# Kernel optimization log

Measured on AMD Instinct MI355X. Metric: run time of the kernel, lower is better.

## Reference

```python
"""One inference step (DEPTH layers) of a hybrid causal decoder with parallel gated branches.

Layer (pre-RMSNorm, plain residual adds):
  h  = x + 1/2 * SwiGLU_1(RMSNorm(x))                       # macaron half-step FFN (before mixing)
  u  = RMSNorm(h)                                           # shared normalised input of all mixers
  [B | C | V | Z | Gc | Gp] = u @ w_in                      # single combined input projection
  conv branch  : y_c = (B * conv3(C * V)) @ w_conv_out      # depthwise causal width-3 conv
  pool branch  : per group g (windows 2,4,8,16): trailing mean over k_g positions minus token,
                 per-group linear map 256->512, concat -> D_MODEL, per-channel scale
  merge        : m = sigmoid(Gc) * y_c + sigmoid(Gp) * y_p ; h = h + m @ w_o
  h  = h + 1/2 * SwiGLU_2(RMSNorm(h))                       # macaron half-step FFN (after mixing)
Final RMSNorm. 16 learned meta tokens are prepended to prompt sequences and dropped from y_prompt.

Inputs:
  x_prompt   (BATCH, SEQ, D_MODEL)          prompt tokens at positions 16..SEQ+15
  x_sample   (DEC_BATCH, DEC_SEQ, D_MODEL)  sample tokens at positions PAST_LEN..PAST_LEN+DEC_SEQ-1
  state_conv (DEPTH, DEC_BATCH, CONV_W-1, D_CONV)   last 2 pre-conv rows (C*V)
  state_pool (DEPTH, DEC_BATCH, MAX_WIN-1, D_POOL)  last 15 pooling-input rows (Z)
  weights (leading DEPTH axis for per-layer weights)
Output tuple:
  (y_prompt (BATCH, SEQ, D_MODEL),
   y_sample (DEC_BATCH, DEC_SEQ, D_MODEL),
   new_conv_prompt (DEPTH, BATCH, CONV_W-1, D_CONV),
   new_pool_prompt (DEPTH, BATCH, MAX_WIN-1, D_POOL),
   new_conv_sample (DEPTH, DEC_BATCH, CONV_W-1, D_CONV),
   new_pool_sample (DEPTH, DEC_BATCH, MAX_WIN-1, D_POOL))
"""
import jax, jax.numpy as jnp
from jax import lax

D_MODEL = 2048
BATCH = 4
SEQ = 2048
DEPTH = 1
DEC_BATCH = 128
DEC_SEQ = 8
PAST_LEN = 16384

N_META = 16
D_CONV = D_MODEL
CONV_W = 3
D_POOL = D_MODEL // 2
POOL_WINDOWS = (2, 4, 8, 16)
N_POOL_GROUPS = len(POOL_WINDOWS)
POOL_GROUP = D_POOL // N_POOL_GROUPS
POOL_OUT_GROUP = D_MODEL // N_POOL_GROUPS
MAX_WIN = max(POOL_WINDOWS)
D_FF = ((8 * D_MODEL // 3 + 255) // 256) * 256
D_IN = 3 * D_CONV + D_POOL + 2 * D_MODEL
SPLITS = (D_CONV, 2 * D_CONV, 3 * D_CONV, 3 * D_CONV + D_POOL, 3 * D_CONV + D_POOL + D_MODEL)
EPS = 1e-6


def _rmsnorm(x, g):
    xf = x.astype(jnp.float32)
    r = lax.rsqrt(jnp.mean(xf * xf, axis=-1, keepdims=True) + EPS)
    return (xf * r).astype(x.dtype) * g


def _swiglu(x, wg, wu, wd):
    return (jax.nn.silu(x @ wg) * (x @ wu)) @ wd


def _short_conv(z, buf, w):
    L = z.shape[1]
    zp = jnp.concatenate([buf.astype(z.dtype), z], axis=1)
    y = w[0] * zp[:, 0:L]
    for k in range(1, CONV_W):
        y = y + w[k] * zp[:, k:k + L]
    return y, zp[:, -(CONV_W - 1):]


def _multiscale_pool(z, buf, pos):
    L = z.shape[1]
    P = MAX_WIN - 1
    zp = jnp.concatenate([buf.astype(z.dtype), z], axis=1)
    cs = jnp.cumsum(zp.astype(jnp.float32), axis=1)
    cs = jnp.concatenate([jnp.zeros_like(cs[:, :1]), cs], axis=1)
    outs = []
    for g, k in enumerate(POOL_WINDOWS):
        c0, c1 = g * POOL_GROUP, (g + 1) * POOL_GROUP
        s = cs[:, P + 1:P + 1 + L, c0:c1] - cs[:, P + 1 - k:P + 1 - k + L, c0:c1]
        cnt = jnp.minimum(k, pos + 1).astype(jnp.float32)[None, :, None]
        outs.append(s / cnt - z[:, :, c0:c1].astype(jnp.float32))
    pooled = jnp.stack(outs, axis=2).astype(z.dtype)
    return pooled, zp[:, -P:]


def _layer(x, conv_buf, pool_buf, pos, norm_ffn1, w1g, w1u, w1d, norm_mix, w_in, conv_w,
           w_conv_out, w_pool_group, pool_scale, w_o, norm_ffn2, w2g, w2u, w2d):
    b, L, _ = x.shape
    h = x + 0.5 * _swiglu(_rmsnorm(x, norm_ffn1), w1g, w1u, w1d)
    u = _rmsnorm(h, norm_mix)
    proj = u @ w_in
    b_gate, c_gate, v, z_pool, g_conv, g_pool = jnp.split(proj, SPLITS, axis=-1)
    conv_y, conv_state = _short_conv(c_gate * v, conv_buf, conv_w)
    y_conv = (b_gate * conv_y) @ w_conv_out
    pooled, pool_state = _multiscale_pool(z_pool, pool_buf, pos)
    y_pool = jnp.einsum('blgc,gcd->blgd', pooled, w_pool_group).reshape(b, L, D_MODEL) * pool_scale
    merged = jax.nn.sigmoid(g_conv) * y_conv + jax.nn.sigmoid(g_pool) * y_pool
    h = h + merged @ w_o
    h = h + 0.5 * _swiglu(_rmsnorm(h, norm_ffn2), w2g, w2u, w2d)
    return h, conv_state, pool_state


def setup_inputs(seed: int = 0) -> dict:
    key = jax.random.key(seed)
    ks = jax.random.split(key, 24)
    f32 = jnp.float32

    def nrm(k, shape, fan_in):
        return jax.random.normal(k, shape, f32) * (fan_in ** -0.5)

    def gain(k, shape):
        return 1.0 + 0.02 * jax.random.normal(k, shape, f32)

    return {
        "x_prompt": jax.random.normal(ks[0], (BATCH, SEQ, D_MODEL), f32),
        "x_sample": jax.random.normal(ks[1], (DEC_BATCH, DEC_SEQ, D_MODEL), f32),
        "state_conv": jax.random.normal(ks[2], (DEPTH, DEC_BATCH, CONV_W - 1, D_CONV), f32),
        "state_pool": jax.random.normal(ks[3], (DEPTH, DEC_BATCH, MAX_WIN - 1, D_POOL), f32),
        "meta_tokens": jax.random.normal(ks[4], (N_META, D_MODEL), f32),
        "norm_ffn1": gain(ks[5], (DEPTH, D_MODEL)),
        "w_ffn1_gate": nrm(ks[6], (DEPTH, D_MODEL, D_FF), D_MODEL),
        "w_ffn1_up": nrm(ks[7], (DEPTH, D_MODEL, D_FF), D_MODEL),
        "w_ffn1_down": nrm(ks[8], (DEPTH, D_FF, D_MODEL), D_FF),
        "norm_mix": gain(ks[9], (DEPTH, D_MODEL)),
        "w_in": nrm(ks[10], (DEPTH, D_MODEL, D_IN), D_MODEL),
        "conv_w": nrm(ks[11], (DEPTH, CONV_W, D_CONV), CONV_W),
        "w_conv_out": nrm(ks[12], (DEPTH, D_CONV, D_MODEL), D_CONV),
        "w_pool_group": nrm(ks[13], (DEPTH, N_POOL_GROUPS, POOL_GROUP, POOL_OUT_GROUP), POOL_GROUP),
        "pool_scale": gain(ks[14], (DEPTH, D_MODEL)),
        "w_o": nrm(ks[15], (DEPTH, D_MODEL, D_MODEL), D_MODEL),
        "norm_ffn2": gain(ks[16], (DEPTH, D_MODEL)),
        "w_ffn2_gate": nrm(ks[17], (DEPTH, D_MODEL, D_FF), D_MODEL),
        "w_ffn2_up": nrm(ks[18], (DEPTH, D_MODEL, D_FF), D_MODEL),
        "w_ffn2_down": nrm(ks[19], (DEPTH, D_FF, D_MODEL), D_FF),
        "norm_final": gain(ks[20], (D_MODEL,)),
    }


def reference(x_prompt, x_sample, state_conv, state_pool, meta_tokens, norm_ffn1, w_ffn1_gate,
              w_ffn1_up, w_ffn1_down, norm_mix, w_in, conv_w, w_conv_out, w_pool_group,
              pool_scale, w_o, norm_ffn2, w_ffn2_gate, w_ffn2_up, w_ffn2_down, norm_final):
    meta = jnp.broadcast_to(meta_tokens.astype(x_prompt.dtype)[None], (BATCH, N_META, D_MODEL))
    hp = jnp.concatenate([meta, x_prompt], axis=1)
    pos_p = jnp.arange(N_META + SEQ, dtype=jnp.int32)
    pos_s = PAST_LEN + jnp.arange(DEC_SEQ, dtype=jnp.int32)
    hs = x_sample
    conv_p, pool_p, conv_s, pool_s = [], [], [], []
    for l in range(DEPTH):
        lw = (norm_ffn1[l], w_ffn1_gate[l], w_ffn1_up[l], w_ffn1_down[l], norm_mix[l], w_in[l],
              conv_w[l], w_conv_out[l], w_pool_group[l], pool_scale[l], w_o[l], norm_ffn2[l],
              w_ffn2_gate[l], w_ffn2_up[l], w_ffn2_down[l])
        zbuf_c = jnp.zeros((BATCH, CONV_W - 1, D_CONV), hp.dtype)
        zbuf_p = jnp.zeros((BATCH, MAX_WIN - 1, D_POOL), hp.dtype)
        hp, cp, pp = _layer(hp, zbuf_c, zbuf_p, pos_p, *lw)
        hs, cs_, ps_ = _layer(hs, state_conv[l], state_pool[l], pos_s, *lw)
        conv_p.append(cp)
        pool_p.append(pp)
        conv_s.append(cs_)
        pool_s.append(ps_)
    y_prompt = _rmsnorm(hp[:, N_META:], norm_final)
    y_sample = _rmsnorm(hs, norm_final)
    new_conv_prompt = jnp.stack(conv_p, axis=0)
    new_pool_prompt = jnp.stack(pool_p, axis=0)
    new_conv_sample = jnp.stack(conv_s, axis=0)
    new_pool_sample = jnp.stack(pool_s, axis=0)
    return (y_prompt, y_sample, new_conv_prompt, new_pool_prompt, new_conv_sample, new_pool_sample)
```

## Files before the change

kernel.hip:

```cpp
#include <hip/hip_runtime.h>
#include <hip/hip_cooperative_groups.h>
#include <cstdio>
#include <cstdint>
namespace cg = cooperative_groups;

namespace pg8 {
#define PG8_LAS __attribute__((address_space(3)))
typedef unsigned short bf16_t;
typedef short bf16x8 __attribute__((ext_vector_type(8)));
typedef float f32x4 __attribute__((ext_vector_type(4)));
typedef unsigned u32x4 __attribute__((ext_vector_type(4)));
constexpr int BM = 256, BK = 64, HALF = 128, HTB = HALF * BK * 2  , STAGE_BYTES = 8 * HTB, NXCD = 8, WGM = 8;

__host__ __device__ __forceinline__ int lds_byte(int r, int c) { const int st = (r >> 4) * 2 + (c >> 5), rr = r & 15, cc = c & 31, ob = rr * 64 + cc * 2; return st * 1024 + (ob ^ (((ob >> 9) & 1) << 5)); }
__host__ __device__ __forceinline__ void stage_rc(int b, int& R, int& C) { const int st = b / 1024, sb = b % 1024, swz = sb ^ (((sb >> 9) & 1) << 5); R = (st >> 1) * 16 + swz / 64; C = (st & 1) * 32 + (swz % 64) / 2; }
__host__ __device__ __forceinline__ int perm32(int rho) { const int n = rho >> 4, i = rho & 15; return 8 * (i >> 2) + 4 * n + (i & 3); }

struct Unit { int pm, pn, kt0, nkt, slab; };
struct Gemm { const bf16_t* A; const bf16_t* Bt; int M, N, K, lda, ldb, agrp; };
__device__ __forceinline__ size_t acolb(const Gemm& g, const Unit& u) { return g.agrp ? (size_t)((u.pn >> 1) * 256) * 2 : (size_t)0; }

struct StaticOrder {
    int nM, nN, nwg, G, c, nt;
    __host__ __device__ void init(int M, int N, int K, int G_, int c_) { nM = M / BM; nN = N / BM; nwg = nM * nN; G = G_; c = c_; nt = K / BK; }
    __host__ __device__ bool next(int i, Unit& u) const {
        const long L = (long)i * G + c; if (L >= nwg) return false;
        int wgid = (int)L; { const int q = nwg / NXCD, r = nwg % NXCD, xcd = wgid % NXCD, off = wgid / NXCD; wgid = (xcd < r ? xcd * (q + 1) : r * (q + 1) + (xcd - r) * q) + off; }
        const int nig = WGM * nN, gid = wgid / nig, fm = gid * WGM, gsz = (nM - fm) < WGM ? (nM - fm) : WGM;
        u.pm = fm + ((wgid % nig) % gsz); u.pn = (wgid % nig) / gsz; u.kt0 = 0; u.nkt = nt; u.slab = -1; return true;
    }
    __device__ __forceinline__ void a_ready(const Unit&) const {}
    __device__ __forceinline__ void done(const Unit&) const {}
};
struct TailOrder {
    int c, nt;
    __host__ __device__ void init(int K, int c_) { c = c_; nt = K / BK; }
    __host__ __device__ bool next(int i, Unit& u) const {
        if (i == 0) { const int x = c & 7, idx = c >> 3; u.pm = 4 * x + (idx >> 3); u.pn = idx & 7; u.kt0 = 0; u.nkt = nt; u.slab = -1; return true; }
        if (i == 1 && c < 240) { const int j = c / 6, ch = c - 6 * j, np = nt >> 1, base = np / 6, rem = np % 6, p0 = ch * base + (ch < rem ? ch : rem), pc = base + (ch < rem ? 1 : 0);
            u.pm = 32 + (j >> 3); u.pn = j & 7; u.kt0 = 2 * p0; u.nkt = 2 * pc; u.slab = c; return true; }
        return false;
    }
    __device__ __forceinline__ void a_ready(const Unit&) const {}
    __device__ __forceinline__ void done(const Unit&) const {}
};

__device__ __forceinline__ unsigned cvt_pk_bf16(float lo, float hi) { unsigned r; asm volatile("v_cvt_pk_bf16_f32 %0, %1, %2" : "=v"(r) : "v"(lo), "v"(hi)); return r; }
__device__ __forceinline__ float bf_lo(unsigned w) { return __uint_as_float(w << 16); }
__device__ __forceinline__ float bf_hi(unsigned w) { return __uint_as_float(w & 0xffff0000u); }
__device__ __forceinline__ float sigmoidf_(float x) { return __builtin_amdgcn_rcpf(1.0f + __builtin_amdgcn_exp2f(-1.4426950408889634f * x)); }
__device__ __forceinline__ u32x4 pack8(const f32x4& a, const f32x4& b) { u32x4 w; w.x = cvt_pk_bf16(a[0], a[1]); w.y = cvt_pk_bf16(a[2], a[3]); w.z = cvt_pk_bf16(b[0], b[1]); w.w = cvt_pk_bf16(b[2], b[3]); return w; }
__device__ __forceinline__ void unpack8(const u32x4& w, f32x4& a, f32x4& b) { a = (f32x4){bf_lo(w.x), bf_hi(w.x), bf_lo(w.y), bf_hi(w.y)}; b = (f32x4){bf_lo(w.z), bf_hi(w.z), bf_lo(w.w), bf_hi(w.w)}; }

struct EpiSwiglu {
    static constexpr bool PERM = true, AFTER_DRAIN = false;
    bf16_t* O; int ldc;
    __device__ __forceinline__ void operator()(const f32x4 (&acc)[2][2][4][2], const Unit& u, int wr, int wc, int fr, int fq) const {
        const int row0 = u.pm * BM + wr * 64 + fr, col0 = u.pn * HALF + wc * 32 + 8 * fq;
#pragma unroll
        for (int ai = 0; ai < 2; ++ai)
#pragma unroll
            for (int m = 0; m < 4; ++m) {
                f32x4 v[2];
#pragma unroll
                for (int n = 0; n < 2; ++n) { const f32x4 gt = acc[ai][0][m][n], up = acc[ai][1][m][n];
#pragma unroll
                    for (int e = 0; e < 4; ++e) v[n][e] = gt[e] * sigmoidf_(gt[e]) * up[e]; }
                *(u32x4*)(O + (size_t)(row0 + ai * HALF + m * 16) * ldc + col0) = pack8(v[0], v[1]);
            }
    }
};
struct EpiResid {
    static constexpr bool PERM = false, AFTER_DRAIN = false;
    float* H; int ldc; float s; float* SL;
    __device__ __forceinline__ void operator()(const f32x4 (&acc)[2][2][4][2], const Unit& u, int wr, int wc, int fr, int fq) const {
        if (u.slab >= 0) {
            float* base = SL + (size_t)u.slab * (BM * BM) + (size_t)(wr * 64 + fr) * BM + wc * 32 + 4 * fq;
#pragma unroll
            for (int ai = 0; ai < 2; ++ai)
#pragma unroll
                for (int m = 0; m < 4; ++m)
#pragma unroll
                    for (int bj = 0; bj < 2; ++bj)
#pragma unroll
                        for (int n = 0; n < 2; ++n) *(f32x4*)(base + (size_t)(ai * HALF + m * 16) * BM + bj * HALF + n * 16) = acc[ai][bj][m][n];
            return;
        }
        const int row0 = u.pm * BM + wr * 64 + fr, col0 = u.pn * BM + wc * 32 + 4 * fq;
#pragma unroll
        for (int ai = 0; ai < 2; ++ai)
#pragma unroll
            for (int m = 0; m < 4; ++m) { float* rowp = H + (size_t)(row0 + ai * HALF + m * 16) * ldc + col0;
#pragma unroll
                for (int bj = 0; bj < 2; ++bj)
#pragma unroll
                    for (int n = 0; n < 2; ++n) { f32x4* p = (f32x4*)(rowp + bj * HALF + n * 16); const f32x4 h = *p; *p = h + acc[ai][bj][m][n] * s; }
                if (m & 1) asm volatile("" ::: "memory"); }
    }
};
struct EpiProj {
    static constexpr bool PERM = true, AFTER_DRAIN = false;
    bf16_t *BG, *CV, *Z, *SGC, *SGP;
    __device__ __forceinline__ void operator()(const f32x4 (&acc)[2][2][4][2], const Unit& u, int wr, int wc, int fr, int fq) const {
        const int row0 = u.pm * BM + wr * 64 + fr, pn = u.pn;
        if (pn >= 8 && pn < 24) {
            const int col0 = (pn - 8) * HALF + wc * 32 + 8 * fq;
#pragma unroll
            for (int ai = 0; ai < 2; ++ai)
#pragma unroll
                for (int m = 0; m < 4; ++m)
                    *(u32x4*)(CV + (size_t)(row0 + ai * HALF + m * 16) * 2048 + col0) = pack8(acc[ai][0][m][0] * acc[ai][1][m][0], acc[ai][0][m][1] * acc[ai][1][m][1]);
        } else {
            bf16_t* base; int ld, ct; bool sg;
            if (pn < 8) { base = BG; ld = 2048; ct = pn; sg = false; }
            else if (pn < 28) { base = Z; ld = 1024; ct = pn - 24; sg = false; }
            else if (pn < 36) { base = SGC; ld = 2048; ct = pn - 28; sg = true; }
            else { base = SGP; ld = 2048; ct = pn - 36; sg = true; }
            const int col0 = ct * BM + wc * 32 + 8 * fq;
#pragma unroll
            for (int ai = 0; ai < 2; ++ai)
#pragma unroll
                for (int m = 0; m < 4; ++m) { bf16_t* rowp = base + (size_t)(row0 + ai * HALF + m * 16) * ld + col0;
#pragma unroll
                    for (int bj = 0; bj < 2; ++bj) { f32x4 v0 = acc[ai][bj][m][0], v1 = acc[ai][bj][m][1];
                        if (sg) {
#pragma unroll
                            for (int e = 0; e < 4; ++e) { v0[e] = sigmoidf_(v0[e]); v1[e] = sigmoidf_(v1[e]); } }
                        *(u32x4*)(rowp + bj * HALF) = pack8(v0, v1); } }
        }
    }
};
struct EpiPool {
    static constexpr bool PERM = true, AFTER_DRAIN = false;
    bf16_t* SGP; const float* ps;
    __device__ __forceinline__ void operator()(const f32x4 (&acc)[2][2][4][2], const Unit& u, int wr, int wc, int fr, int fq) const {
        const int row0 = u.pm * BM + wr * 64 + fr, col0 = u.pn * BM + wc * 32 + 8 * fq;
#pragma unroll
        for (int ai = 0; ai < 2; ++ai)
#pragma unroll
            for (int m = 0; m < 4; ++m) { bf16_t* rowp = SGP + (size_t)(row0 + ai * HALF + m * 16) * 2048 + col0;
#pragma unroll
                for (int bj = 0; bj < 2; ++bj) { u32x4* p = (u32x4*)(rowp + bj * HALF); f32x4 g0, g1; unpack8(*p, g0, g1);
                    const f32x4 s0 = *(const f32x4*)(ps + col0 + bj * HALF), s1 = *(const f32x4*)(ps + col0 + bj * HALF + 4);
                    *p = pack8(g0 * s0 * acc[ai][bj][m][0], g1 * s1 * acc[ai][bj][m][1]); }
                asm volatile("" ::: "memory"); }
    }
};
struct EpiMerge {
    static constexpr bool PERM = true, AFTER_DRAIN = false;
    bf16_t* SGC; const bf16_t* MP;
    __device__ __forceinline__ void operator()(const f32x4 (&acc)[2][2][4][2], const Unit& u, int wr, int wc, int fr, int fq) const {
        const int row0 = u.pm * BM + wr * 64 + fr, col0 = u.pn * BM + wc * 32 + 8 * fq;
#pragma unroll
        for (int ai = 0; ai < 2; ++ai)
#pragma unroll
            for (int m = 0; m < 4; ++m) { const size_t off = (size_t)(row0 + ai * HALF + m * 16) * 2048 + col0;
#pragma unroll
                for (int bj = 0; bj < 2; ++bj) { u32x4* p = (u32x4*)(SGC + off + bj * HALF); f32x4 g0, g1, q0, q1; unpack8(*p, g0, g1); unpack8(*(const u32x4*)(MP + off + bj * HALF), q0, q1);
                    *p = pack8(g0 * acc[ai][bj][m][0] + q0, g1 * acc[ai][bj][m][1] + q1); }
                if (m & 1) asm volatile("" ::: "memory"); }
    }
};

template <class Epi, class Sched, bool ALIGN_EPI = false, bool SP2 = false>
__device__ __forceinline__ void gemm_phase(PG8_LAS unsigned char* lds, const Gemm g, const Sched& S, const Epi& E) {
    int tid_ = threadIdx.x; asm volatile("" : "+v"(tid_));
    const int tid = tid_, wid = __builtin_amdgcn_readfirstlane(tid >> 6), lane = tid & 63, wr = wid >> 2, wc = wid & 3, fr = lane & 15, fq = lane >> 4;

    unsigned voffA[2], voffB[2];
#pragma unroll
    for (int i = 0; i < 2; ++i) { int R, C; stage_rc(tid * 16 + i * 8192, R, C); const int Rb = Epi::PERM ? ((R & ~31) + perm32(R & 31)) : R;
        voffA[i] = (unsigned)(R * g.lda + C) * 2u; voffB[i] = (unsigned)(Rb * g.ldb + C) * 2u; }
    const size_t kstep = (size_t)(BK * 2);
    const size_t hstepA = (size_t)HALF * g.lda * 2, hstepB = (size_t)HALF * g.ldb * 2;
    const size_t tstepA = 2 * hstepA, tstepB = 2 * hstepB;
    const unsigned ldsw = (unsigned)wid * 1024u;
    const int aoff = lds_byte(wr * 64 + fr, fq * 8), boff = lds_byte(wc * 32 + fr, fq * 8);
#define PG8_SA(b, h) (((b) * 2 + (h)) * HTB)
#define PG8_SB(b, h) ((4 + (b) * 2 + (h)) * HTB)
// ... 109 lines not shown
constexpr int MS_ROWS = DECB * DECS;
constexpr int MREAL = MP_ROWS + MS_ROWS;
constexpr int MPAD = 9472;
constexpr float EPS = 1e-6f;
constexpr int NWAVES = 8;

constexpr size_t O_YP = 0, O_YS = O_YP + (size_t)NB * SEQ * DM, O_NCP = O_YS + (size_t)MS_ROWS * DM, O_NPP = O_NCP + (size_t)NB * 2 * DM,
                 O_NCS = O_NPP + (size_t)NB * 15 * DPOOL, O_NPS = O_NCS + (size_t)DECB * 2 * DM, O_END = O_NPS + (size_t)DECB * 15 * DPOOL;

constexpr size_t MiB = 1u << 20;
constexpr size_t WS_W1GU = 1 * MiB;
constexpr size_t WS_W1D = WS_W1GU + 44 * MiB;
constexpr size_t WS_WIN = WS_W1D + 22 * MiB;
constexpr size_t WS_WCO = WS_WIN + 44 * MiB;
constexpr size_t WS_WPG = WS_WCO + 8 * MiB;
constexpr size_t WS_WO = WS_WPG + 1 * MiB;
constexpr size_t WS_W2GU = WS_WO + 8 * MiB;
constexpr size_t WS_W2D = WS_W2GU + 44 * MiB;
constexpr size_t WS_H = WS_W2D + 22 * MiB;
constexpr size_t WS_R = WS_H + 74 * MiB;
constexpr size_t WS_BG = WS_R, WS_CV = WS_R + 37 * MiB, WS_SGC = WS_R + 74 * MiB, WS_SGP = WS_R + 111 * MiB, WS_Z = WS_R + 148 * MiB, WS_PL = WS_Z + 19 * MiB;
constexpr size_t WS_XN1 = WS_SGP;
constexpr size_t WS_END = WS_PL + 19 * MiB;
static_assert((size_t)MPAD * DFF * 2 <= 111 * MiB, "ACT fits below XN1");

#define GAS __attribute__((address_space(1)))
#define LAS __attribute__((address_space(3)))
typedef unsigned short bf16;
typedef unsigned v4u __attribute__((ext_vector_type(4)));
typedef float f32x4 __attribute__((ext_vector_type(4)));
#define LDS_WAIT() asm volatile("s_waitcnt lgkmcnt(0)" ::: "memory")
constexpr int LDS_BYTES = 147456;

struct Args {
    const float *x_prompt, *x_sample, *state_conv, *state_pool, *meta, *norm_ffn1, *w1g, *w1u, *w1d, *norm_mix, *w_in, *conv_w, *w_conv_out, *w_pool, *pool_scale, *w_o, *norm_ffn2, *w2g, *w2u, *w2d, *norm_final;
    float* out; unsigned char* ws;
};

__device__ __forceinline__ unsigned pk2(float lo, float hi) { return pg8::cvt_pk_bf16(lo, hi); }
__device__ __forceinline__ float wave_sum(float v) {
#pragma unroll
    for (int o = 1; o < 64; o <<= 1) v += __shfl_xor(v, o);
    return v;
}
__device__ __forceinline__ const float* src_row(const Args& a, int r) {
    if (r < MP_ROWS) { const int b = r / LP, t = r - b * LP; return t < NMETA ? a.meta + (size_t)t * DM : a.x_prompt + ((size_t)b * SEQ + (t - NMETA)) * DM; }
    if (r < MREAL) return a.x_sample + (size_t)(r - MP_ROWS) * DM;
    return nullptr;
}
__device__ __forceinline__ void p0_transpose_item(const float* W, int N, bf16* WT, int K, int k0, int n0, int drow0, LAS float* scr, int lane) {
    const int lr = lane >> 4, lc = (lane & 15) * 4;
    f32x4 v[16];
#pragma unroll
    for (int i = 0; i < 16; ++i) v[i] = *(const f32x4*)(W + (size_t)(k0 + 4 * i + lr) * N + n0 + lc);
#pragma unroll
    for (int i = 0; i < 16; ++i) { LAS float* s = scr + (4 * i + lr) * 65 + lc; s[0] = v[i].x; s[1] = v[i].y; s[2] = v[i].z; s[3] = v[i].w; }
    LDS_WAIT(); asm volatile("" ::: "memory");
    const int c = lane & 7;
#pragma unroll
    for (int j = 0; j < 8; ++j) { const int n = (lane >> 3) + 8 * j; const LAS float* s = scr + (8 * c) * 65 + n;
        v4u o; o.x = pk2(s[0 * 65], s[1 * 65]); o.y = pk2(s[2 * 65], s[3 * 65]); o.z = pk2(s[4 * 65], s[5 * 65]); o.w = pk2(s[6 * 65], s[7 * 65]);
        *(v4u*)(WT + (size_t)(drow0 + n) * K + k0 + 8 * c) = o; }
    LDS_WAIT(); asm volatile("" ::: "memory");
}
__device__ __forceinline__ bool p0_job(int& r, const float* W, int K, int N, bf16* WT, int kind, int roff, LAS float* scr, int lane) {
    const int nb = N / 64, items = (K / 64) * nb;
    if (r >= items) { r -= items; return false; }
    const int kb = r / nb, n0 = (r % nb) * 64;
    int d;
    if (kind == 0) d = roff + n0;
    else if (kind == 1) d = (n0 >> 7) * 256 + (n0 & 127);
    else if (kind == 2) d = (n0 >> 7) * 256 + 128 + (n0 & 127);
    else { if (n0 < 2048 || n0 >= 6144) d = n0; else if (n0 < 4096) { const int j = n0 - 2048; d = 2048 + (j >> 7) * 256 + (j & 127); } else { const int j = n0 - 4096; d = 2048 + (j >> 7) * 256 + 128 + (j & 127); } }
    p0_transpose_item(W, N, WT, K, kb * 64, n0, d, scr, lane);
    return true;
}
__device__ __forceinline__ f32x4 slab_sum(const float* SL, int m, int j, int lane) {
    const float* p = SL + (size_t)(((m >> 8) - 32) * 8 + j) * 6 * 65536 + (size_t)(m & 255) * 256 + 4 * lane;
    f32x4 a = *(const f32x4*)p;
#pragma unroll
    for (int ch = 1; ch < 6; ++ch) a += *(const f32x4*)(p + (size_t)ch * 65536);
    return a;
}
__device__ __forceinline__ void rms_row_bf16(const float* xrow, const float* g, bf16* orow, float* hcopy, int lane, const float* SL = nullptr, float sc = 0.f, int m = 0) {
    f32x4 v[8]; float s = 0.f;
    if (xrow) {
        if (SL && m >= 8192) {
            hcopy = (float*)xrow;
#pragma unroll
            for (int j = 0; j < 8; ++j) { v[j] = ((const f32x4*)xrow)[lane + 64 * j] + slab_sum(SL, m, j, lane) * sc; s += (v[j].x * v[j].x + v[j].y * v[j].y) + (v[j].z * v[j].z + v[j].w * v[j].w); }
        } else {
#pragma unroll
        for (int j = 0; j < 8; ++j) { v[j] = ((const f32x4*)xrow)[lane + 64 * j]; s += (v[j].x * v[j].x + v[j].y * v[j].y) + (v[j].z * v[j].z + v[j].w * v[j].w); }
        }
    } else {
#pragma unroll
        for (int j = 0; j < 8; ++j) v[j] = (f32x4){0.f, 0.f, 0.f, 0.f};
    }
    const float r = 1.0f / sqrtf(wave_sum(s) * (1.0f / DM) + EPS);
#pragma unroll
    for (int j = 0; j < 8; ++j) {
        if (hcopy) ((f32x4*)hcopy)[lane + 64 * j] = v[j];
        const f32x4 gg = ((const f32x4*)g)[lane + 64 * j];
        const unsigned lo = pk2(v[j].x * r * gg.x, v[j].y * r * gg.y), hi = pk2(v[j].z * r * gg.z, v[j].w * r * gg.w);
        ((unsigned long long*)orow)[lane + 64 * j] = (unsigned long long)lo | ((unsigned long long)hi << 32);
    }
}
__device__ __forceinline__ void load8_bf16(const bf16* p, float (&o)[8]) { const v4u w = *(const v4u*)p; o[0] = pg8::bf_lo(w.x); o[1] = pg8::bf_hi(w.x); o[2] = pg8::bf_lo(w.y); o[3] = pg8::bf_hi(w.y); o[4] = pg8::bf_lo(w.z); o[5] = pg8::bf_hi(w.z); o[6] = pg8::bf_lo(w.w); o[7] = pg8::bf_hi(w.w); }
__device__ __forceinline__ void load8_f32(const float* p, float (&o)[8]) { const f32x4 a = ((const f32x4*)p)[0], b = ((const f32x4*)p)[1]; o[0] = a.x; o[1] = a.y; o[2] = a.z; o[3] = a.w; o[4] = b.x; o[5] = b.y; o[6] = b.z; o[7] = b.w; }
__device__ __forceinline__ void store8_f32(float* p, const float (&o)[8]) { ((f32x4*)p)[0] = (f32x4){o[0], o[1], o[2], o[3]}; ((f32x4*)p)[1] = (f32x4){o[4], o[5], o[6], o[7]}; }


#define XB_TMO      128
#define XB_XCNT(j)  (256  + 64 * (j))
#define XB_XSUB(j)  (1280 + 64 * (j))
#define XB_XGEN(j)  (2304 + 64 * (j))
#define XB_TOP      3328
#define XB_TOPGEN   3392
#define XCD_BAR_WORDS 3456
#define XB_SPIN_CAP (1u << 18)

__device__ __forceinline__ unsigned xb_ld(unsigned* p)              { return __hip_atomic_load(p, __ATOMIC_RELAXED, __HIP_MEMORY_SCOPE_AGENT); }
__device__ __forceinline__ unsigned xb_add(unsigned* p, unsigned v) { return __hip_atomic_fetch_add(p, v, __ATOMIC_RELAXED, __HIP_MEMORY_SCOPE_AGENT); }
__device__ __forceinline__ unsigned xb_xcc_id() { return (unsigned)__builtin_amdgcn_s_getreg((3 << 11) | 20) & 0xFu; }
#define XB_SPIN(cond, bar) do { unsigned _sp = 0; while (cond) { __builtin_amdgcn_s_sleep(1); \
    if ((++_sp & 255u) == 0u) { if (xb_ld(&(bar)[XB_TMO])) break; if (_sp > XB_SPIN_CAP) { atomicAdd(&(bar)[XB_TMO], 1u); break; } } } } while (0)

struct XcdBarrier {
    unsigned* bar; unsigned x;
    volatile LAS unsigned* st;
};

__device__ __forceinline__ XcdBarrier xcd_barrier_post(unsigned* bar, volatile LAS unsigned* st) {
    XcdBarrier b; b.bar = bar; b.x = xb_xcc_id(); b.st = st;
    if (threadIdx.x == 0) (void)xb_add(&bar[XB_XCNT(b.x)], 1u);
    return b;
}
__device__ __forceinline__ void xcd_barrier_complete(unsigned* bar, unsigned x, unsigned& nloc, unsigned& nx) {
    const unsigned G = gridDim.x * gridDim.y * gridDim.z;
    unsigned sum, cnt, mine, sp = 0u;
    for (;;) {
        sum = 0u; cnt = 0u; mine = 0u;
#pragma unroll
        for (unsigned j = 0; j < 16; ++j) { const unsigned c = xb_ld(&bar[XB_XCNT(j)]); sum += c; cnt += (c > 0u) ? 1u : 0u; mine = (j == x) ? c : mine; }
        if (sum == G) break;
        __builtin_amdgcn_s_sleep(1);
        if ((++sp & 255u) == 0u) { if (xb_ld(&bar[XB_TMO])) break; if (sp > XB_SPIN_CAP) { atomicAdd(&bar[XB_TMO], 1u); break; } }
    }
    nloc = mine > 0u ? mine : 1u; nx = cnt > 0u ? cnt : 1u;
}

__device__ __forceinline__ void xcd_barrier(const XcdBarrier& b) {
    asm volatile("s_waitcnt vmcnt(0)" ::: "memory");
    __syncthreads();
    if (threadIdx.x == 0) {
        unsigned* bar = b.bar;
        __builtin_amdgcn_s_waitcnt(0);
        unsigned nloc = b.st[0], nx = b.st[1];
        if (nloc == 0u) { xcd_barrier_complete(bar, b.x, nloc, nx); b.st[0] = nloc; b.st[1] = nx; }
        const unsigned old = xb_add(&bar[XB_XSUB(b.x)], 1u);
        const unsigned gen = old / nloc;
        if (old + 1u == (gen + 1u) * nloc) {
            __builtin_amdgcn_fence(__ATOMIC_RELEASE, "agent");
            asm volatile("s_waitcnt vmcnt(0)" ::: "memory");
            const unsigned og = xb_add(&bar[XB_TOP], 1u);
            const unsigned tg = og / nx;
            if (og + 1u == (tg + 1u) * nx) xb_add(&bar[XB_TOPGEN], 1u);
            else XB_SPIN(xb_ld(&bar[XB_TOPGEN]) == tg, bar);
            __builtin_amdgcn_fence(__ATOMIC_ACQUIRE, "agent");
            xb_add(&bar[XB_XGEN(b.x)], 1u);
            asm volatile("s_waitcnt vmcnt(0)" ::: "memory");
        } else {
            XB_SPIN(xb_ld(&bar[XB_XGEN(b.x)]) == gen, bar);
            __builtin_amdgcn_fence(__ATOMIC_ACQUIRE, "agent");
            asm volatile("s_waitcnt vmcnt(0)" ::: "memory");
        }
    }
    __syncthreads();
}

__global__ void __launch_bounds__(NWAVES * 64) fwd_megakernel(Args a) {
    extern __shared__ __attribute__((aligned(16))) unsigned char lds_raw[];
    cg::grid_group grid = cg::this_grid();
    LAS unsigned char* lds = (LAS unsigned char*)lds_raw;
    const int tid = threadIdx.x, lane = tid & 63, wave = __builtin_amdgcn_readfirstlane(tid >> 6);
    const int G = gridDim.x, bx = blockIdx.x;
    const int gw = bx * NWAVES + wave, NGW = G * NWAVES;
    unsigned char* ws = a.ws;
    bf16 *W1GU = (bf16*)(ws + WS_W1GU), *W1D = (bf16*)(ws + WS_W1D), *WIN = (bf16*)(ws + WS_WIN), *WCO = (bf16*)(ws + WS_WCO), *WPG = (bf16*)(ws + WS_WPG), *WO = (bf16*)(ws + WS_WO),
         *W2GU = (bf16*)(ws + WS_W2GU), *W2D = (bf16*)(ws + WS_W2D);
    float* H = (float*)(ws + WS_H);
    bf16 *ACT = (bf16*)(ws + WS_R), *BG = (bf16*)(ws + WS_BG), *CV = (bf16*)(ws + WS_CV), *SGC = (bf16*)(ws + WS_SGC), *SGP = (bf16*)(ws + WS_SGP), *Z = (bf16*)(ws + WS_Z), *PL = (bf16*)(ws + WS_PL);
    bf16 *XN1 = (bf16*)(ws + WS_XN1), *XN = (bf16*)(ws + WS_W1GU);
    float* SLAB = (float*)(ws + WS_SGP);
    volatile LAS unsigned* MISC = (volatile LAS unsigned*)(lds + LDS_BYTES - 128);
    if (tid < 32) MISC[tid] = 0u;
    unsigned* barw = (unsigned*)ws;
    if (bx == 0) for (int i = tid; i < XCD_BAR_WORDS; i += NWAVES * 64) __hip_atomic_store(barw + i, 0u, __ATOMIC_RELAXED, __HIP_MEMORY_SCOPE_AGENT);
    __syncthreads();

    {
        LAS float* scr = (LAS float*)(lds + wave * 16640);
        constexpr int IT_GU = (DM / 64) * (DFF / 64), IT_D = (DFF / 64) * (DM / 64), IT_IN = (DM / 64) * (DIN / 64), IT_SQ = (DM / 64) * (DM / 64), IT_PG = (256 / 64) * (512 / 64);
        constexpr int NITEMS = 4 * IT_GU + 2 * IT_D + IT_IN + 2 * IT_SQ + 4 * IT_PG;
        for (int it = gw; it < NITEMS; it += NGW) {
            int r = it;
            if (p0_job(r, a.w1g, DM, DFF, W1GU, 1, 0, scr, lane)) continue;
            if (p0_job(r, a.w1u, DM, DFF, W1GU, 2, 0, scr, lane)) continue;
            if (p0_job(r, a.w1d, DFF, DM, W1D, 0, 0, scr, lane)) continue;
            if (p0_job(r, a.w_in, DM, DIN, WIN, 3, 0, scr, lane)) continue;
            if (p0_job(r, a.w_conv_out, DM, DM, WCO, 0, 0, scr, lane)) continue;
            if (p0_job(r, a.w_o, DM, DM, WO, 0, 0, scr, lane)) continue;
            if (p0_job(r, a.w2g, DM, DFF, W2GU, 1, 0, scr, lane)) continue;
            if (p0_job(r, a.w2u, DM, DFF, W2GU, 2, 0, scr, lane)) continue;
            if (p0_job(r, a.w2d, DFF, DM, W2D, 0, 0, scr, lane)) continue;
            if (p0_job(r, a.w_pool + 0 * 256 * 512, 256, 512, WPG, 0, 0, scr, lane)) continue;
            if (p0_job(r, a.w_pool + 1 * 256 * 512, 256, 512, WPG, 0, 512, scr, lane)) continue;
            if (p0_job(r, a.w_pool + 2 * 256 * 512, 256, 512, WPG, 0, 1024, scr, lane)) continue;
            p0_job(r, a.w_pool + 3 * 256 * 512, 256, 512, WPG, 0, 1536, scr, lane);
        }
        for (int m = gw; m < MPAD; m += NGW) rms_row_bf16(src_row(a, m), a.norm_ffn1, XN1 + (size_t)m * DM, H + (size_t)m * DM, lane);
    }
    grid.sync();
    const XcdBarrier bar = xcd_barrier_post(barw, MISC + 8);

    {
        pg8::Gemm g{XN1, W1GU, MPAD, 2 * DFF, DM, DM, DM, 0}; pg8::StaticOrder S; S.init(MPAD, 2 * DFF, DM, G, bx);
        pg8::EpiSwiglu E{ACT, DFF};
        pg8::gemm_phase<pg8::EpiSwiglu, pg8::StaticOrder, true, true>(lds, g, S, E);
    }
    xcd_barrier(bar);
    {
        pg8::Gemm g{ACT, W1D, MPAD, DM, DFF, DFF, DFF, 0}; pg8::TailOrder S; S.init(DFF, bx);
        pg8::EpiResid E{H, DM, 0.5f, SLAB};
        pg8::gemm_phase<pg8::EpiResid, pg8::TailOrder, true, true>(lds, g, S, E);
    }
    xcd_barrier(bar);
    for (int m = gw; m < MPAD; m += NGW) rms_row_bf16(H + (size_t)m * DM, a.norm_mix, XN + (size_t)m * DM, nullptr, lane, SLAB, 0.5f, m);
    xcd_barrier(bar);
    {
        pg8::Gemm g{XN, WIN, MPAD, DIN, DM, DM, DM, 0}; pg8::StaticOrder S; S.init(MPAD, DIN, DM, G, bx);
        pg8::EpiProj E{BG, CV, Z, SGC, SGP};
        pg8::gemm_phase<pg8::EpiProj, pg8::StaticOrder, true, true>(lds, g, S, E);
    }
    xcd_barrier(bar);
    for (int m = gw; m < MREAL; m += NGW) {
        const bool smp = m >= MP_ROWS;
        int sq, t, L;
        if (smp) { sq = (m - MP_ROWS) >> 3; t = (m - MP_ROWS) & 7; L = DECS; } else { sq = m / LP; t = m - sq * LP; L = LP; }
        const float* sc = a.state_conv + (size_t)sq * 2 * DM;
        const float* sp = a.state_pool + (size_t)sq * 15 * DPOOL;
        float* ncv = (t >= L - 2) ? (smp ? a.out + O_NCS + ((size_t)sq * 2 + (t - (L - 2))) * DM : a.out + O_NCP + ((size_t)sq * 2 + (t - (L - 2))) * DM) : nullptr;
#pragma unroll 1
        for (int j = 0; j < 4; ++j) {
            const int col = 512 * j + 8 * lane;
            float c0[8], c1[8], c2[8], bg[8], w0[8], w1[8], w2[8], o[8];
            load8_bf16(CV + (size_t)m * DM + col, c2);
            if (t >= 1) load8_bf16(CV + (size_t)(m - 1) * DM + col, c1); else if (smp) load8_f32(sc + (size_t)1 * DM + col, c1); else {
#pragma unroll
                for (int e = 0; e < 8; ++e) c1[e] = 0.f; }
            if (t >= 2) load8_bf16(CV + (size_t)(m - 2) * DM + col, c0); else if (smp) load8_f32(sc + (size_t)t * DM + col, c0); else {
#pragma unroll
                for (int e = 0; e < 8; ++e) c0[e] = 0.f; }
            load8_bf16(BG + (size_t)m * DM + col, bg);
            load8_f32(a.conv_w + col, w0); load8_f32(a.conv_w + DM + col, w1); load8_f32(a.conv_w + 2 * DM + col, w2);
#pragma unroll
            for (int e = 0; e < 8; ++e) o[e] = bg[e] * (w0[e] * c0[e] + w1[e] * c1[e] + w2[e] * c2[e]);
            v4u w; w.x = pk2(o[0], o[1]); w.y = pk2(o[2], o[3]); w.z = pk2(o[4], o[5]); w.w = pk2(o[6], o[7]);
            *(v4u*)(BG + (size_t)m * DM + col) = w;
            if (ncv) store8_f32(ncv + col, c2);
        }
        float* npp = nullptr;
        if (smp) npp = a.out + O_NPS + ((size_t)sq * 15 + 7 + t) * DPOOL; else if (t >= L - 15) npp = a.out + O_NPP + ((size_t)sq * 15 + (t - (L - 15))) * DPOOL;
#pragma unroll 1
        for (int j = 0; j < 2; ++j) {
            const int col = 512 * j + 8 * lane, gq = col >> 8, k = 2 << gq, kmax = j ? 16 : 4;
            float z0[8], s[8], zi[8];
            load8_bf16(Z + (size_t)m * DPOOL + col, z0);
#pragma unroll
            for (int e = 0; e < 8; ++e) s[e] = z0[e];
#pragma unroll 1
            for (int i = 1; i < kmax; ++i) {
                if (t - i >= 0) load8_bf16(Z + (size_t)(m - i) * DPOOL + col, zi);
                else if (smp) load8_f32(sp + (size_t)(15 + t - i) * DPOOL + col, zi);
                else break;
                if (i < k) {
#pragma unroll
                    for (int e = 0; e < 8; ++e) s[e] += zi[e]; }
            }
            const int cnt = smp ? k : (k < t + 1 ? k : t + 1);
            const float inv = 1.0f / (float)cnt;
            float o[8];
#pragma unroll
            for (int e = 0; e < 8; ++e) o[e] = s[e] * inv - z0[e];
            v4u w; w.x = pk2(o[0], o[1]); w.y = pk2(o[2], o[3]); w.z = pk2(o[4], o[5]); w.w = pk2(o[6], o[7]);
            *(v4u*)(PL + (size_t)m * DPOOL + col) = w;
            if (npp) store8_f32(npp + col, z0);
            if (smp && t < 7) { float q[8]; load8_f32(sp + (size_t)(8 + t) * DPOOL + col, q); store8_f32(a.out + O_NPS + ((size_t)sq * 15 + t) * DPOOL + col, q); }
        }
    }
    xcd_barrier(bar);
    {
        pg8::Gemm g{PL, WPG, MPAD, DM, 256, DPOOL, 256, 1}; pg8::StaticOrder S; S.init(MPAD, DM, 256, G, bx);
        pg8::EpiPool E{SGP, a.pool_scale};
        pg8::gemm_phase<pg8::EpiPool, pg8::StaticOrder, true, true>(lds, g, S, E);
    }
    __syncthreads();
    {
        pg8::Gemm g{BG, WCO, MPAD, DM, DM, DM, DM, 0}; pg8::StaticOrder S; S.init(MPAD, DM, DM, G, bx);
        pg8::EpiMerge E{SGC, SGP};
        pg8::gemm_phase<pg8::EpiMerge, pg8::StaticOrder, true, true>(lds, g, S, E);
    }
    xcd_barrier(bar);
    {
        pg8::Gemm g{SGC, WO, MPAD, DM, DM, DM, DM, 0}; pg8::TailOrder S; S.init(DM, bx);
        pg8::EpiResid E{H, DM, 1.0f, SLAB};
        pg8::gemm_phase<pg8::EpiResid, pg8::TailOrder, true, true>(lds, g, S, E);
    }
    xcd_barrier(bar);
    for (int m = gw; m < MPAD; m += NGW) rms_row_bf16(H + (size_t)m * DM, a.norm_ffn2, XN + (size_t)m * DM, nullptr, lane, SLAB, 1.0f, m);
    xcd_barrier(bar);
    {
        pg8::Gemm g{XN, W2GU, MPAD, 2 * DFF, DM, DM, DM, 0}; pg8::StaticOrder S; S.init(MPAD, 2 * DFF, DM, G, bx);
        pg8::EpiSwiglu E{ACT, DFF};
        pg8::gemm_phase<pg8::EpiSwiglu, pg8::StaticOrder, true, true>(lds, g, S, E);
    }
    xcd_barrier(bar);
    {
        pg8::Gemm g{ACT, W2D, MPAD, DM, DFF, DFF, DFF, 0}; pg8::TailOrder S; S.init(DFF, bx);
        pg8::EpiResid E{H, DM, 0.5f, SLAB};
        pg8::gemm_phase<pg8::EpiResid, pg8::TailOrder, true, true>(lds, g, S, E);
    }
    xcd_barrier(bar);
    for (int m = gw; m < MREAL; m += NGW) {
        float* dst;
        if (m < MP_ROWS) { const int b = m / LP, t = m - b * LP; if (t < NMETA) continue; dst = a.out + O_YP + ((size_t)b * SEQ + (t - NMETA)) * DM; }
        else dst = a.out + O_YS + (size_t)(m - MP_ROWS) * DM;
        const float* hr = H + (size_t)m * DM;
        f32x4 v[8]; float s = 0.f;
#pragma unroll
        for (int j = 0; j < 8; ++j) { v[j] = ((const f32x4*)hr)[lane + 64 * j]; if (m >= 8192) v[j] += slab_sum(SLAB, m, j, lane) * 0.5f; s += (v[j].x * v[j].x + v[j].y * v[j].y) + (v[j].z * v[j].z + v[j].w * v[j].w); }
        const float r = 1.0f / sqrtf(wave_sum(s) * (1.0f / DM) + EPS);
#pragma unroll
        for (int j = 0; j < 8; ++j) { const f32x4 gg = ((const f32x4*)a.norm_final)[lane + 64 * j]; ((f32x4*)dst)[lane + 64 * j] = v[j] * r * gg; }
    }
}

extern "C" void kernel_launch(void* const* d_in, const int* in_sizes, int n_in, void* d_out, int out_size, void* d_ws, size_t ws_size, hipStream_t stream) {
    static int grid = 0;
    if (grid == 0) {
        if (n_in != 21 || (size_t)out_size != O_END || ws_size < WS_END) { fprintf(stderr, "kernel_launch: unexpected shapes: n_in %d out %d ws %zu (need %zu)\n", n_in, out_size, ws_size, (size_t)WS_END); grid = -1; return; }
        int dev = 0, cus = 0, per_cu = 0;
        hipGetDevice(&dev); hipDeviceGetAttribute(&cus, hipDeviceAttributeMultiprocessorCount, dev);
        if (hipFuncSetAttribute((const void*)fwd_megakernel, hipFuncAttributeMaxDynamicSharedMemorySize, LDS_BYTES) != hipSuccess) { fprintf(stderr, "kernel_launch: hipFuncSetAttribute failed\n"); grid = -1; return; }
        if (hipOccupancyMaxActiveBlocksPerMultiprocessor(&per_cu, (const void*)fwd_megakernel, NWAVES * 64, LDS_BYTES) != hipSuccess || per_cu < 1) { fprintf(stderr, "kernel_launch: occupancy query failed (%d)\n", per_cu); (void)hipGetLastError(); per_cu = 1; }
        grid = cus * 1;
        fprintf(stderr, "kernel_launch: grid %d (cus %d, per_cu %d)\n", grid, cus, per_cu);
    }
    if (grid < 0) return;
    Args a{};
    a.x_prompt = (const float*)d_in[0]; a.x_sample = (const float*)d_in[1]; a.state_conv = (const float*)d_in[2]; a.state_pool = (const float*)d_in[3]; a.meta = (const float*)d_in[4];
    a.norm_ffn1 = (const float*)d_in[5]; a.w1g = (const float*)d_in[6]; a.w1u = (const float*)d_in[7]; a.w1d = (const float*)d_in[8]; a.norm_mix = (const float*)d_in[9]; a.w_in = (const float*)d_in[10];
    a.conv_w = (const float*)d_in[11]; a.w_conv_out = (const float*)d_in[12]; a.w_pool = (const float*)d_in[13]; a.pool_scale = (const float*)d_in[14]; a.w_o = (const float*)d_in[15];
    a.norm_ffn2 = (const float*)d_in[16]; a.w2g = (const float*)d_in[17]; a.w2u = (const float*)d_in[18]; a.w2d = (const float*)d_in[19]; a.norm_final = (const float*)d_in[20];
    a.out = (float*)d_out; a.ws = (unsigned char*)d_ws;
    void* args[] = {&a};
    hipError_t e = hipLaunchCooperativeKernel((const void*)fwd_megakernel, dim3(grid), dim3(NWAVES * 64), args, LDS_BYTES, stream);
    if (e != hipSuccess) fprintf(stderr, "kernel_launch: cooperative launch failed: %s (grid %d)\n", hipGetErrorString(e), grid);
}
```

Before: 2.038 ms.

## Read residual from inputs in FFN1 epilogue and unroll conv/pool row pass

```diff
diff --git a/kernel.hip b/kernel.hip
--- a/kernel.hip
+++ b/kernel.hip
@@ -70,9 +70,10 @@
             }
     }
 };
-struct EpiResid {
+template <bool FROMX> struct EpiResid {
     static constexpr bool PERM = false, AFTER_DRAIN = false;
     float* H; int ldc; float s; float* SL;
+    const float *xp, *xs, *meta;
     __device__ __forceinline__ void operator()(const f32x4 (&acc)[2][2][4][2], const Unit& u, int wr, int wc, int fr, int fq) const {
         if (u.slab >= 0) {
             float* base = SL + (size_t)u.slab * (BM * BM) + (size_t)(wr * 64 + fr) * BM + wc * 32 + 4 * fq;
@@ -90,11 +91,16 @@
 #pragma unroll
         for (int ai = 0; ai < 2; ++ai)
 #pragma unroll
-            for (int m = 0; m < 4; ++m) { float* rowp = H + (size_t)(row0 + ai * HALF + m * 16) * ldc + col0;
+            for (int m = 0; m < 4; ++m) { const int r = row0 + ai * HALF + m * 16; float* rowp = H + (size_t)r * ldc + col0;
+                const float* srcp = rowp;
+                if (FROMX) {
+                    const int b = r / 2064, t = r - b * 2064;
+                    srcp = (t < 16 ? meta + (size_t)t * 2048 : xp + ((size_t)b * 2048 + (t - 16)) * 2048) + col0;
+                }
 #pragma unroll
                 for (int bj = 0; bj < 2; ++bj)
 #pragma unroll
-                    for (int n = 0; n < 2; ++n) { f32x4* p = (f32x4*)(rowp + bj * HALF + n * 16); const f32x4 h = *p; *p = h + acc[ai][bj][m][n] * s; }
+                    for (int n = 0; n < 2; ++n) { const f32x4 h = *(const f32x4*)(srcp + bj * HALF + n * 16); *(f32x4*)(rowp + bj * HALF + n * 16) = h + acc[ai][bj][m][n] * s; }
                 if (m & 1) asm volatile("" ::: "memory"); }
     }
 };
@@ -370,25 +376,19 @@
     for (int ch = 1; ch < 6; ++ch) a += *(const f32x4*)(p + (size_t)ch * 65536);
     return a;
 }
-__device__ __forceinline__ void rms_row_bf16(const float* xrow, const float* g, bf16* orow, float* hcopy, int lane, const float* SL = nullptr, float sc = 0.f, int m = 0) {
+__device__ __forceinline__ void rms_row_bf16(const float* xrow, const float* g, bf16* orow, float* hout, int lane, const float* SL = nullptr, float sc = 0.f, int m = 0) {
     f32x4 v[8]; float s = 0.f;
-    if (xrow) {
-        if (SL && m >= 8192) {
-            hcopy = (float*)xrow;
-#pragma unroll
-            for (int j = 0; j < 8; ++j) { v[j] = ((const f32x4*)xrow)[lane + 64 * j] + slab_sum(SL, m, j, lane) * sc; s += (v[j].x * v[j].x + v[j].y * v[j].y) + (v[j].z * v[j].z + v[j].w * v[j].w); }
-        } else {
-#pragma unroll
-        for (int j = 0; j < 8; ++j) { v[j] = ((const f32x4*)xrow)[lane + 64 * j]; s += (v[j].x * v[j].x + v[j].y * v[j].y) + (v[j].z * v[j].z + v[j].w * v[j].w); }
-        }
-    } else {
-#pragma unroll
-        for (int j = 0; j < 8; ++j) v[j] = (f32x4){0.f, 0.f, 0.f, 0.f};
+    const bool red = SL && m >= 8192;
+#pragma unroll
+    for (int j = 0; j < 8; ++j) {
+        v[j] = xrow ? ((const f32x4*)xrow)[lane + 64 * j] : (f32x4){0.f, 0.f, 0.f, 0.f};
+        if (red) v[j] += slab_sum(SL, m, j, lane) * sc;
+        s += (v[j].x * v[j].x + v[j].y * v[j].y) + (v[j].z * v[j].z + v[j].w * v[j].w);
     }
     const float r = 1.0f / sqrtf(wave_sum(s) * (1.0f / DM) + EPS);
 #pragma unroll
     for (int j = 0; j < 8; ++j) {
-        if (hcopy) ((f32x4*)hcopy)[lane + 64 * j] = v[j];
+        if (hout) ((f32x4*)hout)[lane + 64 * j] = v[j];
         const f32x4 gg = ((const f32x4*)g)[lane + 64 * j];
         const unsigned lo = pk2(v[j].x * r * gg.x, v[j].y * r * gg.y), hi = pk2(v[j].z * r * gg.z, v[j].w * r * gg.w);
         ((unsigned long long*)orow)[lane + 64 * j] = (unsigned long long)lo | ((unsigned long long)hi << 32);
@@ -398,6 +398,81 @@
 __device__ __forceinline__ void load8_f32(const float* p, float (&o)[8]) { const f32x4 a = ((const f32x4*)p)[0], b = ((const f32x4*)p)[1]; o[0] = a.x; o[1] = a.y; o[2] = a.z; o[3] = a.w; o[4] = b.x; o[5] = b.y; o[6] = b.z; o[7] = b.w; }
 __device__ __forceinline__ void store8_f32(float* p, const float (&o)[8]) { ((f32x4*)p)[0] = (f32x4){o[0], o[1], o[2], o[3]}; ((f32x4*)p)[1] = (f32x4){o[4], o[5], o[6], o[7]}; }
 
+
+__device__ __forceinline__ void acc8_bf16(const v4u& w, float msk, float (&s)[8]) {
+    s[0] += msk * pg8::bf_lo(w.x); s[1] += msk * pg8::bf_hi(w.x); s[2] += msk * pg8::bf_lo(w.y); s[3] += msk * pg8::bf_hi(w.y);
+    s[4] += msk * pg8::bf_lo(w.z); s[5] += msk * pg8::bf_hi(w.z); s[6] += msk * pg8::bf_lo(w.w); s[7] += msk * pg8::bf_hi(w.w);
+}
+template <bool SMP>
+__device__ __forceinline__ void p3b_row(const Args& a, int m, int lane, bf16* BG, const bf16* CV, const bf16* Z, bf16* PL) {
+    int sq, t;
+    if (SMP) { sq = (m - MP_ROWS) >> 3; t = (m - MP_ROWS) & 7; } else { sq = m / LP; t = m - sq * LP; }
+    constexpr int L = SMP ? DECS : LP;
+    const float* sc = a.state_conv + (size_t)sq * 2 * DM;
+    const float* sp = a.state_pool + (size_t)sq * 15 * DPOOL;
+    float* ncv = (t >= L - 2) ? a.out + (SMP ? O_NCS : O_NCP) + ((size_t)sq * 2 + (t - (L - 2))) * DM : nullptr;
+    const float m1 = t >= 1 ? 1.f : 0.f, m2 = t >= 2 ? 1.f : 0.f;
+    const int r1 = t >= 1 ? m - 1 : m, r2 = t >= 2 ? m - 2 : m;
+#pragma unroll 2
+    for (int j = 0; j < 4; ++j) {
+        const int col = 512 * j + 8 * lane;
+        float c0[8], c1[8], c2[8], bg[8], w0[8], w1[8], w2[8], o[8];
+        load8_bf16(CV + (size_t)m * DM + col, c2); load8_bf16(CV + (size_t)r1 * DM + col, c1); load8_bf16(CV + (size_t)r2 * DM + col, c0);
+        load8_bf16(BG + (size_t)m * DM + col, bg);
+        load8_f32(a.conv_w + col, w0); load8_f32(a.conv_w + DM + col, w1); load8_f32(a.conv_w + 2 * DM + col, w2);
+#pragma unroll
+        for (int e = 0; e < 8; ++e) { c1[e] *= m1; c0[e] *= m2; }
+        if (SMP) {
+            float s1[8], s0[8];
+            load8_f32(sc + (size_t)DM + col, s1); load8_f32(sc + (size_t)(t == 1 ? DM : 0) + col, s0);
+#pragma unroll
+            for (int e = 0; e < 8; ++e) { c1[e] += (1.f - m1) * s1[e]; c0[e] += (1.f - m2) * s0[e]; }
+        }
+#pragma unroll
+        for (int e = 0; e < 8; ++e) o[e] = bg[e] * (w0[e] * c0[e] + w1[e] * c1[e] + w2[e] * c2[e]);
+        v4u w; w.x = pk2(o[0], o[1]); w.y = pk2(o[2], o[3]); w.z = pk2(o[4], o[5]); w.w = pk2(o[6], o[7]);
+        *(v4u*)(BG + (size_t)m * DM + col) = w;
+        if (ncv) store8_f32(ncv + col, c2);
+    }
+    float* npp = nullptr;
+    if (SMP) npp = a.out + O_NPS + ((size_t)sq * 15 + 7 + t) * DPOOL; else if (t >= L - 15) npp = a.out + O_NPP + ((size_t)sq * 15 + (t - (L - 15))) * DPOOL;
+#pragma unroll
+    for (int j = 0; j < 2; ++j) {
+        const int col = 512 * j + 8 * lane, gq = col >> 8, k = 2 << gq;
+        float z0[8], s[8];
+        load8_bf16(Z + (size_t)m * DPOOL + col, z0);
+#pragma unroll
+        for (int e = 0; e < 8; ++e) s[e] = z0[e];
+        if (j == 0) {
+#pragma unroll
+            for (int i = 1; i < 4; ++i) { const bool in = t - i >= 0; const v4u w = *(const v4u*)(Z + (size_t)(in ? m - i : m) * DPOOL + col); acc8_bf16(w, (in && i < k) ? 1.f : 0.f, s); }
+            if (SMP) {
+#pragma unroll
+                for (int i = 1; i < 4; ++i) { const bool st = t - i < 0; float q[8]; load8_f32(sp + (size_t)(st ? 15 + t - i : 0) * DPOOL + col, q); const float mk = (st && i < k) ? 1.f : 0.f;
+#pragma unroll
+                    for (int e = 0; e < 8; ++e) s[e] += mk * q[e]; }
+            }
+        } else {
+#pragma unroll
+            for (int i = 1; i < 16; ++i) { const bool in = t - i >= 0; const v4u w = *(const v4u*)(Z + (size_t)(in ? m - i : m) * DPOOL + col); acc8_bf16(w, (in && i < k) ? 1.f : 0.f, s); }
+            if (SMP) {
+#pragma unroll
+                for (int i = 1; i < 16; ++i) { const bool st = t - i < 0; float q[8]; load8_f32(sp + (size_t)(st ? 15 + t - i : 0) * DPOOL + col, q); const float mk = (st && i < k) ? 1.f : 0.f;
+#pragma unroll
+                    for (int e = 0; e < 8; ++e) s[e] += mk * q[e]; }
+            }
+        }
+        const int cnt = SMP ? k : (k < t + 1 ? k : t + 1);
+        const float inv = 1.0f / (float)cnt;
+        float o[8];
+#pragma unroll
+        for (int e = 0; e < 8; ++e) o[e] = s[e] * inv - z0[e];
+        v4u w; w.x = pk2(o[0], o[1]); w.y = pk2(o[2], o[3]); w.z = pk2(o[4], o[5]); w.w = pk2(o[6], o[7]);
+        *(v4u*)(PL + (size_t)m * DPOOL + col) = w;
+        if (npp) store8_f32(npp + col, z0);
+        if (SMP && t < 7) { float q[8]; load8_f32(sp + (size_t)(8 + t) * DPOOL + col, q); store8_f32(a.out + O_NPS + ((size_t)sq * 15 + t) * DPOOL + col, q); }
+    }
+}
 
 #define XB_TMO      128
 #define XB_XCNT(j)  (256  + 64 * (j))
@@ -507,7 +582,7 @@
             if (p0_job(r, a.w_pool + 2 * 256 * 512, 256, 512, WPG, 0, 1024, scr, lane)) continue;
             p0_job(r, a.w_pool + 3 * 256 * 512, 256, 512, WPG, 0, 1536, scr, lane);
         }
-        for (int m = gw; m < MPAD; m += NGW) rms_row_bf16(src_row(a, m), a.norm_ffn1, XN1 + (size_t)m * DM, H + (size_t)m * DM, lane);
+        for (int m = gw; m < MPAD; m += NGW) rms_row_bf16(src_row(a, m), a.norm_ffn1, XN1 + (size_t)m * DM, nullptr, lane);
     }
     grid.sync();
     const XcdBarrier bar = xcd_barrier_post(barw, MISC + 8);
@@ -520,11 +595,11 @@
     xcd_barrier(bar);
     {
         pg8::Gemm g{ACT, W1D, MPAD, DM, DFF, DFF, DFF, 0}; pg8::TailOrder S; S.init(DFF, bx);
-        pg8::EpiResid E{H, DM, 0.5f, SLAB};
-        pg8::gemm_phase<pg8::EpiResid, pg8::TailOrder, true, true>(lds, g, S, E);
-    }
-    xcd_barrier(bar);
-    for (int m = gw; m < MPAD; m += NGW) rms_row_bf16(H + (size_t)m * DM, a.norm_mix, XN + (size_t)m * DM, nullptr, lane, SLAB, 0.5f, m);
+        pg8::EpiResid<true> E{H, DM, 0.5f, SLAB, a.x_prompt, a.x_sample, a.meta};
+        pg8::gemm_phase<pg8::EpiResid<true>, pg8::TailOrder, true, true>(lds, g, S, E);
+    }
+    xcd_barrier(bar);
+    for (int m = gw; m < MPAD; m += NGW) { float* hr = H + (size_t)m * DM; if (m < 8192) rms_row_bf16(hr, a.norm_mix, XN + (size_t)m * DM, nullptr, lane); else rms_row_bf16(src_row(a, m), a.norm_mix, XN + (size_t)m * DM, hr, lane, SLAB, 0.5f, m); }
     xcd_barrier(bar);
     {
         pg8::Gemm g{XN, WIN, MPAD, DIN, DM, DM, DM, 0}; pg8::StaticOrder S; S.init(MPAD, DIN, DM, G, bx);
@@ -533,59 +608,7 @@
     }
     xcd_barrier(bar);
     for (int m = gw; m < MREAL; m += NGW) {
-        const bool smp = m >= MP_ROWS;
-        int sq, t, L;
-        if (smp) { sq = (m - MP_ROWS) >> 3; t = (m - MP_ROWS) & 7; L = DECS; } else { sq = m / LP; t = m - sq * LP; L = LP; }
-        const float* sc = a.state_conv + (size_t)sq * 2 * DM;
-        const float* sp = a.state_pool + (size_t)sq * 15 * DPOOL;
-        float* ncv = (t >= L - 2) ? (smp ? a.out + O_NCS + ((size_t)sq * 2 + (t - (L - 2))) * DM : a.out + O_NCP + ((size_t)sq * 2 + (t - (L - 2))) * DM) : nullptr;
-#pragma unroll 1
-        for (int j = 0; j < 4; ++j) {
-            const int col = 512 * j + 8 * lane;
-            float c0[8], c1[8], c2[8], bg[8], w0[8], w1[8], w2[8], o[8];
-            load8_bf16(CV + (size_t)m * DM + col, c2);
-            if (t >= 1) load8_bf16(CV + (size_t)(m - 1) * DM + col, c1); else if (smp) load8_f32(sc + (size_t)1 * DM + col, c1); else {
-#pragma unroll
-                for (int e = 0; e < 8; ++e) c1[e] = 0.f; }
-            if (t >= 2) load8_bf16(CV + (size_t)(m - 2) * DM + col, c0); else if (smp) load8_f32(sc + (size_t)t * DM + col, c0); else {
-#pragma unroll
-                for (int e = 0; e < 8; ++e) c0[e] = 0.f; }
-            load8_bf16(BG + (size_t)m * DM + col, bg);
-            load8_f32(a.conv_w + col, w0); load8_f32(a.conv_w + DM + col, w1); load8_f32(a.conv_w + 2 * DM + col, w2);
-#pragma unroll
-            for (int e = 0; e < 8; ++e) o[e] = bg[e] * (w0[e] * c0[e] + w1[e] * c1[e] + w2[e] * c2[e]);
-            v4u w; w.x = pk2(o[0], o[1]); w.y = pk2(o[2], o[3]); w.z = pk2(o[4], o[5]); w.w = pk2(o[6], o[7]);
-            *(v4u*)(BG + (size_t)m * DM + col) = w;
-            if (ncv) store8_f32(ncv + col, c2);
-        }
-        float* npp = nullptr;
-        if (smp) npp = a.out + O_NPS + ((size_t)sq * 15 + 7 + t) * DPOOL; else if (t >= L - 15) npp = a.out + O_NPP + ((size_t)sq * 15 + (t - (L - 15))) * DPOOL;
-#pragma unroll 1
-        for (int j = 0; j < 2; ++j) {
-            const int col = 512 * j + 8 * lane, gq = col >> 8, k = 2 << gq, kmax = j ? 16 : 4;
-            float z0[8], s[8], zi[8];
-            load8_bf16(Z + (size_t)m * DPOOL + col, z0);
-#pragma unroll
-            for (int e = 0; e < 8; ++e) s[e] = z0[e];
-#pragma unroll 1
-            for (int i = 1; i < kmax; ++i) {
-                if (t - i >= 0) load8_bf16(Z + (size_t)(m - i) * DPOOL + col, zi);
-                else if (smp) load8_f32(sp + (size_t)(15 + t - i) * DPOOL + col, zi);
-                else break;
-                if (i < k) {
-#pragma unroll
-                    for (int e = 0; e < 8; ++e) s[e] += zi[e]; }
-            }
-            const int cnt = smp ? k : (k < t + 1 ? k : t + 1);
-            const float inv = 1.0f / (float)cnt;
-            float o[8];
-#pragma unroll
-            for (int e = 0; e < 8; ++e) o[e] = s[e] * inv - z0[e];
-            v4u w; w.x = pk2(o[0], o[1]); w.y = pk2(o[2], o[3]); w.z = pk2(o[4], o[5]); w.w = pk2(o[6], o[7]);
-            *(v4u*)(PL + (size_t)m * DPOOL + col) = w;
-            if (npp) store8_f32(npp + col, z0);
-            if (smp && t < 7) { float q[8]; load8_f32(sp + (size_t)(8 + t) * DPOOL + col, q); store8_f32(a.out + O_NPS + ((size_t)sq * 15 + t) * DPOOL + col, q); }
-        }
+        if (m >= MP_ROWS) p3b_row<true>(a, m, lane, BG, CV, Z, PL); else p3b_row<false>(a, m, lane, BG, CV, Z, PL);
     }
     xcd_barrier(bar);
     {
@@ -602,11 +625,11 @@
     xcd_barrier(bar);
     {
         pg8::Gemm g{SGC, WO, MPAD, DM, DM, DM, DM, 0}; pg8::TailOrder S; S.init(DM, bx);
-        pg8::EpiResid E{H, DM, 1.0f, SLAB};
-        pg8::gemm_phase<pg8::EpiResid, pg8::TailOrder, true, true>(lds, g, S, E);
-    }
-    xcd_barrier(bar);
-    for (int m = gw; m < MPAD; m += NGW) rms_row_bf16(H + (size_t)m * DM, a.norm_ffn2, XN + (size_t)m * DM, nullptr, lane, SLAB, 1.0f, m);
+        pg8::EpiResid<false> E{H, DM, 1.0f, SLAB, nullptr, nullptr, nullptr};
+        pg8::gemm_phase<pg8::EpiResid<false>, pg8::TailOrder, true, true>(lds, g, S, E);
+    }
+    xcd_barrier(bar);
+    for (int m = gw; m < MPAD; m += NGW) { float* hr = H + (size_t)m * DM; if (m < 8192) rms_row_bf16(hr, a.norm_ffn2, XN + (size_t)m * DM, nullptr, lane); else rms_row_bf16(hr, a.norm_ffn2, XN + (size_t)m * DM, hr, lane, SLAB, 1.0f, m); }
     xcd_barrier(bar);
     {
         pg8::Gemm g{XN, W2GU, MPAD, 2 * DFF, DM, DM, DM, 0}; pg8::StaticOrder S; S.init(MPAD, 2 * DFF, DM, G, bx);
@@ -616,8 +639,8 @@
     xcd_barrier(bar);
     {
         pg8::Gemm g{ACT, W2D, MPAD, DM, DFF, DFF, DFF, 0}; pg8::TailOrder S; S.init(DFF, bx);
-        pg8::EpiResid E{H, DM, 0.5f, SLAB};
-        pg8::gemm_phase<pg8::EpiResid, pg8::TailOrder, true, true>(lds, g, S, E);
+        pg8::EpiResid<false> E{H, DM, 0.5f, SLAB, nullptr, nullptr, nullptr};
+        pg8::gemm_phase<pg8::EpiResid<false>, pg8::TailOrder, true, true>(lds, g, S, E);
     }
     xcd_barrier(bar);
     for (int m = gw; m < MREAL; m += NGW) {
```

Result: faster. 1.982 ms (-2.8%).
